# Kernel tuning notes

Measured on AMD Instinct MI355X. Metric: run time of the kernel, lower is better.

## Reference

```python
import math
import jax, jax.numpy as jnp
from jax import lax

D_MODEL = 1024
BATCH = 8
SEQ = 2048
DEPTH = 1
DEC_BATCH = 128
DEC_SEQ = 8

S5_WIDTH = D_MODEL // 2
S5_GROUP = 16
S5_GROUPS = S5_WIDTH // S5_GROUP
S5_STATE = 64
RWKV_WIDTH = D_MODEL - S5_WIDTH
RWKV_HEAD = 64
RWKV_HEADS = RWKV_WIDTH // RWKV_HEAD
W_LORA = 64
A_LORA = 64
G_LORA = 128
RWKV_COLS = 3 * RWKV_WIDTH + W_LORA + A_LORA + G_LORA
IN_COLS = S5_WIDTH + RWKV_COLS
PEER_HEADS = 8
N_KEYS = 128
N_EXPERTS = N_KEYS * N_KEYS
PEER_TOPK = 16
PEER_KEY_DIM = 128
PEER_HALF = PEER_KEY_DIM // 2
PEER_BLOCK = 128
NORM_EPS = 1e-6
GN_EPS = 64e-5


F32 = jnp.float32


def rmsnorm(x, g):
    x32 = x.astype(F32)
    return x32 * lax.rsqrt(jnp.mean(x32 * x32, axis=-1, keepdims=True) + NORM_EPS) * g.astype(F32)


def s5_mixer(u, h_re0, h_im0, a_re, a_im, log_dt, b_re, b_im, c_re, c_im, d_skip, w_glu, b_glu):
    nb, T, _ = u.shape
    u32 = u.astype(F32)
    ug = u32.reshape(nb, T, S5_GROUPS, S5_GROUP)
    dt = jnp.exp(log_dt.astype(F32))[:, None]
    lam_re, lam_im = a_re.astype(F32), a_im.astype(F32)
    mag = jnp.exp(lam_re * dt)
    ang = lam_im * dt
    lb_re, lb_im = mag * jnp.cos(ang), mag * jnp.sin(ang)
    den = lam_re * lam_re + lam_im * lam_im
    n_re, n_im = lb_re - 1.0, lb_im
    coef_re = (n_re * lam_re + n_im * lam_im) / den
    coef_im = (n_im * lam_re - n_re * lam_im) / den
    b_re32, b_im32 = b_re.astype(F32), b_im.astype(F32)
    bb_re = coef_re[..., None] * b_re32 - coef_im[..., None] * b_im32
    bb_im = coef_re[..., None] * b_im32 + coef_im[..., None] * b_re32
    bu_re = jnp.einsum('btgh,gph->tbgp', ug, bb_re)
    bu_im = jnp.einsum('btgh,gph->tbgp', ug, bb_im)
    h_re0, h_im0 = h_re0.astype(F32), h_im0.astype(F32)
    bu_re = bu_re.at[0].add(lb_re * h_re0 - lb_im * h_im0)
    bu_im = bu_im.at[0].add(lb_re * h_im0 + lb_im * h_re0)
    a_re_t = jnp.broadcast_to(lb_re, (T, 1, S5_GROUPS, S5_STATE))
    a_im_t = jnp.broadcast_to(lb_im, (T, 1, S5_GROUPS, S5_STATE))

    def combine(left, right):
        ar1, ai1, br1, bi1 = left
        ar2, ai2, br2, bi2 = right
        return (ar2 * ar1 - ai2 * ai1, ar2 * ai1 + ai2 * ar1,
                ar2 * br1 - ai2 * bi1 + br2, ar2 * bi1 + ai2 * br1 + bi2)

    _, _, hs_re, hs_im = lax.associative_scan(combine, (a_re_t, a_im_t, bu_re, bu_im), axis=0)
    y = (jnp.einsum('ghp,tbgp->btgh', c_re.astype(F32), hs_re)
         - jnp.einsum('ghp,tbgp->btgh', c_im.astype(F32), hs_im))
    y = y.reshape(nb, T, S5_WIDTH) + d_skip.astype(F32) * u32
    y = jax.nn.gelu(y, approximate=False)
    y = y * jax.nn.sigmoid(y @ w_glu + b_glu)
    return y, hs_re[-1], hs_im[-1]


def rwkv7_mixer(p, shift0, S0, mu, w0, w2, a0, a2, g2, k_k, k_a, r_k, gn_w, gn_b):
    nb, T, _ = p.shape
    p = p.astype(F32)
    p_prev = jnp.concatenate([shift0.astype(F32)[:, None, :], p[:, :-1]], axis=1)
    ps = p + (p_prev - p) * mu.astype(F32)
    o1 = RWKV_WIDTH
    r, k, v, w_lo, a_lo, g_lo = jnp.split(
        ps, [o1, 2 * o1, 3 * o1, 3 * o1 + W_LORA, 3 * o1 + W_LORA + A_LORA], axis=-1)
    w_raw = -jax.nn.softplus(-(w0 + jnp.tanh(w_lo) @ w2)) - 0.5
    decay = jnp.exp(-jnp.exp(w_raw))
    a = jax.nn.sigmoid(a0 + a_lo @ a2)
    g = jax.nn.sigmoid(g_lo) @ g2

    def heads(t):
        return t.reshape(nb, T, RWKV_HEADS, RWKV_HEAD)

    kk = heads(k * k_k)
    kk = kk / jnp.maximum(jnp.linalg.norm(kk, axis=-1, keepdims=True), 1e-12)
    k = k * (1.0 + (a - 1.0) * k_a)
    r_h, w_h, k_h, v_h, a_h = heads(r), heads(decay), heads(k), heads(v), heads(a)

    def step(S, inp):
        r_t, w_t, k_t, v_t, kk_t, a_t = inp
        sa = jnp.einsum('bhvk,bhk->bhv', S, -kk_t)
        S = (S * w_t[:, :, None, :] + sa[..., None] * (kk_t * a_t)[:, :, None, :]
             + v_t[..., None] * k_t[:, :, None, :])
        return S, jnp.einsum('bhvk,bhk->bhv', S, r_t)

    xs = (jnp.swapaxes(r_h, 0, 1), jnp.swapaxes(w_h, 0, 1), jnp.swapaxes(k_h, 0, 1),
          jnp.swapaxes(v_h, 0, 1), jnp.swapaxes(kk, 0, 1), jnp.swapaxes(a_h, 0, 1))
    S_T, y = lax.scan(step, S0.astype(F32), xs)
    y = jnp.swapaxes(y, 0, 1)
    mean = jnp.mean(y, axis=-1, keepdims=True)
    var = jnp.mean(jnp.square(y - mean), axis=-1, keepdims=True)
    y = (y - mean) * lax.rsqrt(var + GN_EPS)
    y = y * gn_w.reshape(RWKV_HEADS, RWKV_HEAD) + gn_b.reshape(RWKV_HEADS, RWKV_HEAD)
    y = y + jnp.sum(r_h * k_h * r_k, axis=-1, keepdims=True) * v_h
    y = y.reshape(nb, T, RWKV_WIDTH) * g
    return y, S_T, p[:, -1]


def peer_ffn(h, w_q, keys1, keys2, u_tab, v_tab):
    T = h.shape[0]
    n_blk = -(-T // PEER_BLOCK)
    hb = jnp.pad(h, ((0, n_blk * PEER_BLOCK - T), (0, 0))).reshape(n_blk, PEER_BLOCK, D_MODEL)
    k1 = keys1.astype(F32)
    k2 = keys2.astype(F32)

    def block(xb):
        q = (xb @ w_q).astype(F32).reshape(PEER_BLOCK, PEER_HEADS, 2, PEER_HALF)
        s1 = jnp.einsum('thd,hnd->thn', q[:, :, 0], k1)
        s2 = jnp.einsum('thd,hnd->thn', q[:, :, 1], k2)
        v1, i1 = lax.top_k(s1, PEER_TOPK)
        v2, i2 = lax.top_k(s2, PEER_TOPK)
        cand = (v1[..., :, None] + v2[..., None, :]).reshape(PEER_BLOCK, PEER_HEADS, PEER_TOPK * PEER_TOPK)
        cidx = (i1[..., :, None] * N_KEYS + i2[..., None, :]).reshape(PEER_BLOCK, PEER_HEADS, PEER_TOPK * PEER_TOPK)
        sc, pos = lax.top_k(cand, PEER_TOPK)
        idx = jnp.take_along_axis(cidx, pos, axis=-1)
        gate = jax.nn.softmax(sc, axis=-1)
        act = jax.nn.gelu(jnp.einsum('thkd,td->thk', jnp.take(u_tab, idx, axis=0), xb), approximate=False)
        return jnp.einsum('thk,thkd->td', gate * act, jnp.take(v_tab, idx, axis=0))

    return lax.map(block, hb).reshape(n_blk * PEER_BLOCK, D_MODEL)[:T]


def hybrid_layer(x, c, s5_re, s5_im, wkv, shift, prm):
    nb, T, _ = x.shape
    mod = jax.nn.silu(c.astype(F32)) @ prm["w_ada"] + prm["b_ada"]
    sh1, sc1, ga1, sh2, sc2, ga2 = jnp.split(mod[:, None, :], 6, axis=-1)
    h = rmsnorm(x, prm["norm1_g"]) * (1.0 + sc1) + sh1
    proj = h @ prm["w_in"]
    y_s5, s5_re, s5_im = s5_mixer(proj[..., :S5_WIDTH], s5_re, s5_im, prm["s5_a_re"], prm["s5_a_im"],
                                  prm["s5_log_dt"], prm["s5_b_re"], prm["s5_b_im"], prm["s5_c_re"],
                                  prm["s5_c_im"], prm["s5_d"], prm["w_glu"], prm["b_glu"])
    y_rw, wkv, shift = rwkv7_mixer(proj[..., S5_WIDTH:], shift, wkv, prm["rwkv_mu"], prm["rwkv_w0"],
                                   prm["rwkv_w2"], prm["rwkv_a0"], prm["rwkv_a2"], prm["rwkv_g2"],
                                   prm["rwkv_k_k"], prm["rwkv_k_a"], prm["rwkv_r_k"],
                                   prm["rwkv_gn_w"], prm["rwkv_gn_b"])
    x = x + ga1 * (jnp.concatenate([y_s5, y_rw], axis=-1) @ prm["w_out"])
    h = rmsnorm(x, prm["norm2_g"]) * (1.0 + sc2) + sh2
    ff = peer_ffn(h.reshape(nb * T, D_MODEL), prm["peer_w_q"], prm["peer_keys1"], prm["peer_keys2"],
                  prm["peer_u"], prm["peer_v"]).reshape(nb, T, D_MODEL)
    x = x + ga2 * ff
    return x, s5_re, s5_im, wkv, shift


def setup_inputs(seed: int = 0) -> dict:
    key = jax.random.key(seed)
    ks = iter(jax.random.split(key, 48))

    def nrm(shape, scale):
        return scale * jax.random.normal(next(ks), shape, F32)

    L = DEPTH
    d = D_MODEL
    a_im = jnp.broadcast_to(jnp.pi * jnp.arange(S5_STATE, dtype=F32), (L, S5_GROUPS, S5_STATE))
    return {
        "x_prompt": nrm((BATCH, SEQ, d), 1.0),
        "x_sample": nrm((DEC_BATCH, DEC_SEQ, d), 1.0),
        "state_s5_re": nrm((L, DEC_BATCH, S5_GROUPS, S5_STATE), 0.1),
        "state_s5_im": nrm((L, DEC_BATCH, S5_GROUPS, S5_STATE), 0.1),
        "state_wkv": nrm((L, DEC_BATCH, RWKV_HEADS, RWKV_HEAD, RWKV_HEAD), 0.1),
        "state_shift": nrm((L, DEC_BATCH, RWKV_COLS), 1.0),
        "c_prompt": nrm((BATCH, d), 1.0),
        "c_sample": nrm((DEC_BATCH, d), 1.0),
        "w_ada": nrm((L, d, 6 * d), 0.5 * d ** -0.5),
        "b_ada": nrm((L, 6 * d), 0.01),
        "norm1_g": 1.0 + nrm((L, d), 0.02),
        "norm2_g": 1.0 + nrm((L, d), 0.02),
        "w_in": nrm((L, d, IN_COLS), d ** -0.5),
        "w_out": nrm((L, S5_WIDTH + RWKV_WIDTH, d), (S5_WIDTH + RWKV_WIDTH) ** -0.5),
        "s5_a_re": -0.5 + nrm((L, S5_GROUPS, S5_STATE), 0.01),
        "s5_a_im": a_im + nrm((L, S5_GROUPS, S5_STATE), 0.01),
        "s5_log_dt": jax.random.uniform(next(ks), (L, S5_GROUPS), F32, math.log(1e-3), math.log(1e-1)),
        "s5_b_re": nrm((L, S5_GROUPS, S5_STATE, S5_GROUP), (2 * S5_GROUP) ** -0.5),
        "s5_b_im": nrm((L, S5_GROUPS, S5_STATE, S5_GROUP), (2 * S5_GROUP) ** -0.5),
        "s5_c_re": nrm((L, S5_GROUPS, S5_GROUP, S5_STATE), S5_STATE ** -0.5),
        "s5_c_im": nrm((L, S5_GROUPS, S5_GROUP, S5_STATE), S5_STATE ** -0.5),
        "s5_d": nrm((L, S5_WIDTH), 1.0),
        "w_glu": nrm((L, S5_WIDTH, S5_WIDTH), S5_WIDTH ** -0.5),
        "b_glu": nrm((L, S5_WIDTH), 0.01),
        "rwkv_mu": jax.random.uniform(next(ks), (L, RWKV_COLS), F32, 0.0, 1.0),
        "rwkv_w0": jax.random.uniform(next(ks), (L, RWKV_WIDTH), F32, -6.0, -1.0),
        "rwkv_w2": nrm((L, W_LORA, RWKV_WIDTH), 0.1),
        "rwkv_a0": nrm((L, RWKV_WIDTH), 0.1),
        "rwkv_a2": nrm((L, A_LORA, RWKV_WIDTH), 0.1),
        "rwkv_g2": nrm((L, G_LORA, RWKV_WIDTH), G_LORA ** -0.5),
        "rwkv_k_k": 0.85 + nrm((L, RWKV_WIDTH), 0.05),
        "rwkv_k_a": 1.0 + nrm((L, RWKV_WIDTH), 0.05),
        "rwkv_r_k": nrm((L, RWKV_HEADS, RWKV_HEAD), 0.1),
        "rwkv_gn_w": 1.0 + nrm((L, RWKV_WIDTH), 0.02),
        "rwkv_gn_b": nrm((L, RWKV_WIDTH), 0.01),
        "peer_w_q": nrm((L, d, PEER_HEADS * PEER_KEY_DIM), d ** -0.5),
        "peer_keys1": nrm((L, PEER_HEADS, N_KEYS, PEER_HALF), PEER_HALF ** -0.5),
# ... rest of the reference not shown
```

## Files before the change

kernel.hip:

```cpp
#include <hip/hip_runtime.h>
#include <hip/hip_cooperative_groups.h>
#include <stdint.h>
#include <stdio.h>
#include <string.h>
namespace cg = cooperative_groups;

#ifndef MULTI
#define MULTI 0
#endif
#ifndef DUP
#define DUP -1
#endif

typedef unsigned short bfu;
using bf16x8 = __attribute__((ext_vector_type(8))) short;
using f32x16 = __attribute__((ext_vector_type(16))) float;

constexpr int NTOK = 17408, NPT = 16384, NSQ = 136, DM = 1024, INC = 2304, RC = 1792;
constexpr int O_S5RE_P = 17825792, O_S5IM_P = 17842176, O_WKV_P = 17858560, O_SH_P = 18120704;
constexpr int O_S5RE_S = 18135040, O_S5IM_S = 18397184, O_WKV_S = 18659328, O_SH_S = 22853632;
constexpr float NORM_EPS = 1e-6f, GN_EPS = 64e-5f;
constexpr int NT = 256;
constexpr int LDS_BYTES = 75776;
constexpr int LDS_JOB = LDS_BYTES - 16;
// ... 120 lines not shown
  if (64 < K) gl(64);
  __syncthreads();
  const int nk = K >> 6;
  for (int kt = 0; kt < nk; ++kt) {
    const unsigned char* ldsA = lds + (kt & 1) * BUF;
    const unsigned char* ldsB = ldsA + 128 * GLD;
    if (kt + 1 < nk) st((kt + 1) & 1);
    if (kt + 2 < nk) gl((kt + 2) * 64);
#pragma unroll
    for (int s = 0; s < 4; ++s) {
      bf16x8 af[MI];
#pragma unroll
      for (int i = 0; i < MI; ++i) af[i] = *(const bf16x8*)(ldsA + (wr * (BM / 2) + i * 32 + l31) * GLD + s * 32 + lh * 16);
      const bf16x8 bf0 = *(const bf16x8*)(ldsB + (wc * 64 + l31) * GLD + s * 32 + lh * 16);
      const bf16x8 bf1 = *(const bf16x8*)(ldsB + (wc * 64 + 32 + l31) * GLD + s * 32 + lh * 16);
#pragma unroll
      for (int i = 0; i < MI; ++i) {
        acc[i][0] = __builtin_amdgcn_mfma_f32_32x32x16_bf16(af[i], bf0, acc[i][0], 0, 0, 0);
        acc[i][1] = __builtin_amdgcn_mfma_f32_32x32x16_bf16(af[i], bf1, acc[i][1], 0, 0, 0);
      }
    }
    __syncthreads();
  }
  {
    float* ct = (float*)lds;
#pragma unroll
    for (int i = 0; i < MI; ++i)
#pragma unroll
      for (int j = 0; j < 2; ++j)
#pragma unroll
        for (int r = 0; r < 16; ++r)
          ct[(wr * (BM / 2) + i * 32 + (r & 3) + 8 * (r >> 2) + 4 * lh) * 132 + wc * 64 + j * 32 + l31] = acc[i][j][r];
    __syncthreads();
#pragma unroll 4
    for (int it = 0; it < BM / 8; ++it) {
      const int idx = it * NT + tid, rl = idx >> 5, c4 = (idx & 31) * 4;
      ep(m0 + rl, n0 + c4, *(const float4*)(ct + rl * 132 + c4));
    }
  }
  __syncthreads();
}
template <class AL, class EP>
__device__ __forceinline__ void gemm_tile(int m0, int n0, int K, const bfu* __restrict__ Bt, AL al, EP ep, unsigned char* lds) {
  gemm_tile_t<128>(m0, n0, K, Bt, al, ep, lds);
}
template <class F128, class F64>
__device__ __forceinline__ void tiles_with_half_tail(int ntn, int tailm, F128 f128, F64 f64) {
  const int full = (136 - tailm) * ntn, total = full + tailm * 2 * ntn;
  for (int t = blockIdx.x; t < total; t += gridDim.x) {
    if (t < full) f128((t / ntn) * 128, (t % ntn) * 128);
    else { const int u = t - full; f64((136 - tailm) * 128 + (u / ntn) * 64, (u % ntn) * 128); }
  }
}

__device__ void phase0(const Params& p, unsigned char* lds) {
  const int tid = threadIdx.x, G = gridDim.x, gtid = blockIdx.x * NT + tid, gsz = G * NT;
  {
    const int lane = tid & 63, l31 = lane & 31, gw = gtid >> 6, nw = gsz >> 6;
    for (int rp = gw; rp < 16384; rp += nw) {
      const int r = rp * 2 + (lane >> 5);
      const bool isv = r >= 16384;
      const int row = r & 16383;
      const float4* src = (const float4*)((isv ? p.pv : p.pu) + (size_t)row * 1024 + l31 * 4);
      float x[32];
#pragma unroll
      for (int i = 0; i < 8; ++i) { const float4 v = src[i * 32]; x[i * 4] = v.x; x[i * 4 + 1] = v.y; x[i * 4 + 2] = v.z; x[i * 4 + 3] = v.w; }
      float m = 0.f;
#pragma unroll
      for (int i = 0; i < 32; ++i) m = fmaxf(m, fabsf(x[i]));
#pragma unroll
      for (int o = 16; o > 0; o >>= 1) m = fmaxf(m, __shfl_xor(m, o));
      {
        const float sc4 = m > 0.f ? 6.f / m : 1.f;
        unsigned wq[4] = {0u, 0u, 0u, 0u};
#pragma unroll
        for (int i = 0; i < 32; ++i) {
          const float a_ = fabsf(x[i]) * sc4;
          const unsigned code = (unsigned)(a_ >= 0.25f) + (unsigned)(a_ >= 0.75f) + (unsigned)(a_ >= 1.25f) + (unsigned)(a_ >= 1.75f) +
                                (unsigned)(a_ >= 2.5f) + (unsigned)(a_ >= 3.5f) + (unsigned)(a_ >= 5.f);
          wq[i >> 3] |= (code | (x[i] < 0.f ? 8u : 0u)) << (4 * (i & 7));
        }
        *(uint4*)((isv ? p.TV : p.TU) + (size_t)row * 512 + l31 * 16) = make_uint4(wq[0], wq[1], wq[2], wq[3]);
        if (l31 == 0) (isv ? p.SV : p.SU)[row] = m > 0.f ? m * (1.f / 6.f) : 1.f;
        continue;
      }
      const float sc = m > 0.f ? 7.5f / m : 1.f;
      unsigned long long w0 = 0ull, w1 = 0ull, w2 = 0ull;
#pragma unroll
      for (int i = 0; i < 32; ++i) {
        const float a_ = fminf(fabsf(x[i]) * sc, 7.5f);
        int code;
        if (a_ < 2.f) code = __float2int_rn(a_ * 8.f);
        else if (a_ < 4.f) code = 8 + __float2int_rn(a_ * 4.f);
        else code = 16 + __float2int_rn(a_ * 2.f);
        code = min(code, 31);
        const unsigned long long c6 = (unsigned long long)((unsigned)code | (x[i] < 0.f ? 32u : 0u));
        const int bit = 6 * i, wi = bit >> 6, sh = bit & 63;
        if (wi == 0) w0 |= c6 << sh; else if (wi == 1) w1 |= c6 << sh; else w2 |= c6 << sh;
        if (sh > 58) { if (wi == 0) w1 |= c6 >> (64 - sh); else if (wi == 1) w2 |= c6 >> (64 - sh); }
      }
      unsigned char* dst = p.TV + (size_t)row * 768;
      *(uint4*)(dst + l31 * 16) = make_uint4((unsigned)w0, (unsigned)(w0 >> 32), (unsigned)w1, (unsigned)(w1 >> 32));
      *(uint2*)(dst + 512 + l31 * 8) = make_uint2((unsigned)w2, (unsigned)(w2 >> 32));
      if (l31 == 0) p.SV[row] = m > 0.f ? m * (1.f / 7.5f) : 1.f;
    }
  }
  for (int i = gtid; i < 65536; i += gsz) { p.K1[i] = f2bf(p.keys1[i]); p.K2[i] = f2bf(p.keys2[i]); }
  {
    auto tr = [&](const float* __restrict__ src, bfu* __restrict__ dst, const int K, const int N) {
      for (int i = gtid; i < N * (K / 8); i += gsz) {
        const int n = i % N, k8 = i / N;
        float v[8];
#pragma unroll
        for (int j = 0; j < 8; ++j) v[j] = src[(size_t)(k8 * 8 + j) * N + n];
        *(uint4*)(dst + (size_t)n * K + k8 * 8) = make_uint4(pk2(v[0], v[1]), pk2(v[2], v[3]), pk2(v[4], v[5]), pk2(v[6], v[7]));
      }
    };
    tr(p.w_in, p.WinT, 1024, 2304);
    tr(p.w_out, p.WoutT, 1024, 1024);
    tr(p.w_q, p.WqT, 1024, 1024);
    tr(p.w_glu, p.WgluT, 512, 512);
    tr(p.w2, p.w2T, 64, 512);
    tr(p.a2, p.a2T, 64, 512);
    tr(p.g2, p.g2T, 128, 512);
  }
  for (int i = gtid; i < 2048; i += gsz) {
    const int g = i >> 6;
    const float dt = expf(p.s5ldt[g]);
    const float lre = p.s5are[i], lim = p.s5aim[i];
    const float mag = expf(lre * dt), ang = lim * dt;
    float sn, cs; sincosf(ang, &sn, &cs);
    const float lbr = mag * cs, lbi = mag * sn;
    p.lbre[i] = lbr; p.lbim[i] = lbi;
    float pr = lbr, pi = lbi;
#pragma unroll
    for (int s = 0; s < 6; ++s) { const float nr = pr * pr - pi * pi, ni = 2.f * pr * pi; pr = nr; pi = ni; }
    p.lbLre[i] = pr; p.lbLim[i] = pi;
    const float den = lre * lre + lim * lim;
    const float nre = lbr - 1.f, nim = lbi;
    const float cr = (nre * lre + nim * lim) / den, ci = (nim * lre - nre * lim) / den;
#pragma unroll
    for (int h = 0; h < 16; ++h) {
      const float br = p.s5bre[i * 16 + h], bi = p.s5bim[i * 16 + h];
      p.BBh[(g * 128 + (i & 63)) * 16 + h] = f2bf(cr * br - ci * bi);
      p.BBh[(g * 128 + 64 + (i & 63)) * 16 + h] = f2bf(cr * bi + ci * br);
    }
  }
  for (int i = gtid; i < 32 * 16 * 64; i += gsz) {
    const int gh = i >> 6, k = i & 63;
    p.CCh[gh * 128 + k] = f2bf(p.s5cre[i]);
    p.CCh[gh * 128 + 64 + k] = f2bf(-p.s5cim[i]);
  }
  {
    float* sc = (float*)lds;
    for (int it = blockIdx.x; it < 17 * 24 * 4; it += G) {
      const int kp = it & 3, slab = (it >> 2) % 24, sg = (it >> 2) / 24;
      __syncthreads();
      for (int i = tid; i < 8 * 256; i += NT) {
        const int sq = sg * 8 + (i >> 8), k = kp * 256 + (i & 255);
        const float c = sq < 8 ? p.cp[sq * 1024 + k] : p.cs[(sq - 8) * 1024 + k];
        sc[i] = c / (1.f + __expf(-c));
      }
      __syncthreads();
      const int col = slab * 256 + tid;
      float acc[8];
#pragma unroll
      for (int i = 0; i < 8; ++i) acc[i] = 0.f;
      const float* wp = p.w_ada + (size_t)(kp * 256) * 6144 + col;
#pragma unroll 4
      for (int k = 0; k < 256; k += 4) {
        float w[4];
#pragma unroll
        for (int j = 0; j < 4; ++j) w[j] = wp[(size_t)(k + j) * 6144];
#pragma unroll
        for (int i = 0; i < 8; ++i) {
          const float4 s4 = *(const float4*)(sc + i * 256 + k);
          acc[i] += s4.x * w[0] + s4.y * w[1] + s4.z * w[2] + s4.w * w[3];
        }
      }
      const float bb = kp == 0 ? p.b_ada[col] : 0.f;
#pragma unroll
      for (int i = 0; i < 8; ++i) atomicAdd(&p.mod[(size_t)(sg * 8 + i) * 6144 + col], acc[i] + bb);
    }
    __syncthreads();
  }
}

__device__ void phase1(const Params& p, unsigned char* lds) {
  const int ntile = 136 * 18;
  for (int t = blockIdx.x; t < ntile; t += gridDim.x) {
    const int mt = t / 18, nt = t % 18;
    auto al = [&](int row, int k, uint4& o0, uint4& o1, uint4& o2, uint4& o3) {
      const uint4* s_ = (const uint4*)(p.H1 + (size_t)row * 1024 + k);
      o0 = s_[0]; o1 = s_[1]; o2 = s_[2]; o3 = s_[3];
    };
    auto ep = [&](int row, int col, float4 v) {
      *(uint2*)(p.PJ + (size_t)row * INC + col) = make_uint2(pk2(v.x, v.y), pk2(v.z, v.w));
      if (col >= 512) {
        if (row < NPT) { if ((row & 2047) == 2047) *(float4*)(p.out + O_SH_P + (row >> 11) * RC + col - 512) = v; }
        else { const int r = row - NPT; if ((r & 7) == 7) *(float4*)(p.out + O_SH_S + (r >> 3) * RC + col - 512) = v; }
      }
    };
    gemm_tile(mt * 128, nt * 128, 1024, p.WinT, al, ep, lds);
  }
}

struct Cx { float r, i; };
__device__ __forceinline__ Cx cfma(const Cx a, const Cx b, const Cx c) { Cx o; o.r = a.r * b.r - a.i * b.i + c.r; o.i = a.r * b.i + a.i * b.r + c.i; return o; }
using f32x4 = __attribute__((ext_vector_type(4))) float;
constexpr int HIMG = 272;
template <int MT, bool OUT>
__device__ __forceinline__ void s5_chunk(const Params& p, const int tok0, const int nvalid, const int g, Cx (&st)[2], const int Gend,
                                         unsigned char* himg, const int lane) {
  const int c = lane & 31, half = lane >> 5;
  Cx l1[2], l2[2], l3[2], l4[2];
#pragma unroll
  for (int s = 0; s < 2; ++s) {
    const int gp = g * 64 + 32 * s + c;
    l1[s].r = p.lbre[gp]; l1[s].i = p.lbim[gp];
    const Cx z = {0.f, 0.f};
    l2[s] = cfma(l1[s], l1[s], z); l3[s] = cfma(l2[s], l1[s], z); l4[s] = cfma(l2[s], l2[s], z);
  }
  bf16x8 bfr[4];
#pragma unroll
  for (int nt = 0; nt < 4; ++nt) bfr[nt] = *(const bf16x8*)(p.BBh + ((size_t)(g * 128 + 32 * nt + c)) * 16 + 8 * half);
  bf16x8 cfr[4];
  float dsk = 0.f;
  if (OUT) {
#pragma unroll
    for (int ks = 0; ks < 4; ++ks) cfr[ks] = *(const bf16x8*)(p.CCh + ((size_t)(g * 16 + (lane & 15))) * 128 + 32 * ks + 8 * (lane >> 4));
    dsk = p.s5d[g * 16 + (lane & 15)];
  }
  Cx endst[2] = {st[0], st[1]};
#pragma unroll
  for (int mt = 0; mt < MT; ++mt) {
    bf16x8 af;
#pragma unroll
    for (int j = 0; j < 8; ++j) af[j] = 0;
    if (32 * mt + c < nvalid) af = *(const bf16x8*)(p.PJ + (size_t)(tok0 + 32 * mt + c) * INC + g * 16 + 8 * half);
#pragma unroll
    for (int s = 0; s < 2; ++s) {
      f32x16 bre, bim;
#pragma unroll
      for (int r = 0; r < 16; ++r) { bre[r] = 0.f; bim[r] = 0.f; }
      bre = __builtin_amdgcn_mfma_f32_32x32x16_bf16(af, bfr[s], bre, 0, 0, 0);
      bim = __builtin_amdgcn_mfma_f32_32x32x16_bf16(af, bfr[2 + s], bim, 0, 0, 0);
      Cx e[4], pe[4];
#pragma unroll
      for (int q = 0; q < 4; ++q) {
        Cx x; x.r = bre[4 * q]; x.i = bim[4 * q];
#pragma unroll
        for (int i = 1; i < 4; ++i) { Cx b_; b_.r = bre[4 * q + i]; b_.i = bim[4 * q + i]; x = cfma(l1[s], x, b_); bre[4 * q + i] = x.r; bim[4 * q + i] = x.i; }
        e[q] = x;
      }
#pragma unroll
      for (int q = 0; q < 4; ++q) { pe[q].r = __shfl_xor(e[q].r, 32); pe[q].i = __shfl_xor(e[q].i, 32); }
      Cx carry = st[s];
      Cx cin[4];
#pragma unroll
      for (int q = 0; q < 4; ++q) {
        const Cx ee = half ? pe[q] : e[q];
        const Cx eo = half ? e[q] : pe[q];
        const Cx cin_e = carry;
        carry = cfma(l4[s], carry, ee);
        if (8 * mt + 2 * q == Gend) endst[s] = carry;
        const Cx cin_o = carry;
        carry = cfma(l4[s], carry, eo);
        if (8 * mt + 2 * q + 1 == Gend) endst[s] = carry;
        cin[q] = half ? cin_o : cin_e;
      }
      st[s] = carry;
      if (OUT) {
        bfu* hi16 = (bfu*)himg;
#pragma unroll
        for (int q = 0; q < 4; ++q)
#pragma unroll
          for (int i = 0; i < 4; ++i) {
            const Cx lp = i == 0 ? l1[s] : (i == 1 ? l2[s] : (i == 2 ? l3[s] : l4[s]));
            Cx b_; b_.r = bre[4 * q + i]; b_.i = bim[4 * q + i];
            const Cx h = cfma(lp, cin[q], b_);
            const int tl = i + 8 * q + 4 * half;
            hi16[tl * (HIMG / 2) + 32 * s + c] = f2bf(h.r);
            hi16[tl * (HIMG / 2) + 64 + 32 * s + c] = f2bf(h.i);
          }
      }
    }
    if (OUT) {
      __builtin_amdgcn_wave_barrier();
#pragma unroll
      for (int rt = 0; rt < 2; ++rt) {
        f32x4 acc = {0.f, 0.f, 0.f, 0.f};
#pragma unroll
        for (int ks = 0; ks < 4; ++ks) {
          const bf16x8 a_ = *(const bf16x8*)(himg + (16 * rt + (lane & 15)) * HIMG + (32 * ks + 8 * (lane >> 4)) * 2);
          acc = __builtin_amdgcn_mfma_f32_16x16x32_bf16(a_, cfr[ks], acc, 0, 0, 0);
        }
#pragma unroll
        for (int r = 0; r < 4; ++r) {
          const int t = 32 * mt + 16 * rt + 4 * (lane >> 4) + r;
          if (t < nvalid) {
            const float u = bf2f(p.PJ[(size_t)(tok0 + t) * INC + g * 16 + (lane & 15)]);
            p.Y5[(size_t)(tok0 + t) * 512 + g * 16 + (lane & 15)] = gelu_(acc[r] + dsk * u);
          }
        }
      }
      __builtin_amdgcn_wave_barrier();
    }
  }
  st[0] = endst[0]; st[1] = endst[1];
}
__device__ void s5_pass_a(const Params& p) {
  const int lane = threadIdx.x & 63, gw = (blockIdx.x * NT + threadIdx.x) >> 6, nw = (gridDim.x * NT) >> 6;
  for (int job = gw; job < 8 * 32 * 32; job += nw) {
    const int c = job & 31, g = (job >> 5) & 31, b = job >> 10;
    Cx st[2] = {{0.f, 0.f}, {0.f, 0.f}};
    s5_chunk<2, false>(p, b * 2048 + c * 64, 64, g, st, 15, nullptr, lane);
    if (lane < 32) {
      float* e = p.E + (size_t)job * 128;
      e[lane] = st[0].r; e[32 + lane] = st[1].r; e[64 + lane] = st[0].i; e[96 + lane] = st[1].i;
    }
  }
}
__device__ void s5_job_c(const Params& p, int bj, bool prompt, unsigned char* lds) {
  const int lane = threadIdx.x & 63, wid = threadIdx.x >> 6;
  unsigned char* himg = lds + wid * (32 * HIMG);
  const int job = bj * 4 + wid;
  const int cc = lane & 31;
  if (prompt) {
    const int c = job & 31, g = (job >> 5) & 31, b = job >> 10;
    Cx L64[2], st[2];
#pragma unroll
    for (int s = 0; s < 2; ++s) { const int gp = g * 64 + 32 * s + cc; L64[s].r = p.lbLre[gp]; L64[s].i = p.lbLim[gp]; st[s].r = 0.f; st[s].i = 0.f; }
    const float* e = p.E + (size_t)(job - c) * 128;
    for (int j = 0; j < c; ++j) {
      Cx e0, e1;
// ... 186 lines not shown
        pv_[0] = bflo(qv.x); pv_[1] = bfhi(qv.x); pv_[2] = bflo(qv.y); pv_[3] = bfhi(qv.y);
      }
      const float c_r[4] = {bflo(cr.x), bfhi(cr.x), bflo(cr.y), bfhi(cr.y)};
      const float c_k[4] = {bflo(ck.x), bfhi(ck.x), bflo(ck.y), bfhi(ck.y)};
      const float c_v[4] = {bflo(cv.x), bfhi(cv.x), bflo(cv.y), bfhi(cv.y)};
      const float ld4[4] = {bflo(ldv.x), bfhi(ldv.x), bflo(ldv.y), bfhi(ldv.y)};
      const float aa4[4] = {bflo(aav.x), bfhi(aav.x), bflo(aav.y), bfhi(aav.y)};
      float r4[4], kx4[4], v4[4], w4[4], kk4[4];
      float ssq = 0.f, bon = 0.f;
#pragma unroll
      for (int j = 0; j < 4; ++j) {
        r4[j] = c_r[j] + (pr[j] - c_r[j]) * mur[j];
        const float kx = c_k[j] + (pk_[j] - c_k[j]) * muk[j];
        v4[j] = c_v[j] + (pv_[j] - c_v[j]) * muv[j];
        w4[j] = __expf(ld4[j]);
        kk4[j] = kx * kkc[j];
        ssq += kk4[j] * kk4[j];
        kx4[j] = kx * (1.f + (aa4[j] - 1.f) * kac[j]);
        bon += r4[j] * kx4[j] * rkc[j];
      }
      ssq = red_lpr<16>(ssq); bon = red_lpr<16>(bon);
      const float inv = rsqrtf(fmaxf(ssq, 1e-24f));
      __syncthreads();
      if (act) {
        *(float4*)(Lr + tt * 64 + k4) = make_float4(r4[0], r4[1], r4[2], r4[3]);
        *(float4*)(Lw + tt * 64 + k4) = make_float4(w4[0], w4[1], w4[2], w4[3]);
        *(float4*)(Lk + tt * 64 + k4) = make_float4(kx4[0], kx4[1], kx4[2], kx4[3]);
        *(float4*)(Lkk + tt * 64 + k4) = make_float4(kk4[0] * inv, kk4[1] * inv, kk4[2] * inv, kk4[3] * inv);
        *(float4*)(Lb + tt * 64 + k4) = make_float4(kk4[0] * inv * aa4[0], kk4[1] * inv * aa4[1], kk4[2] * inv * aa4[2], kk4[3] * inv * aa4[3]);
        *(float4*)(Lv + tt * 64 + k4) = make_float4(v4[0], v4[1], v4[2], v4[3]);
        (rg == 0 ? p.BON : p.BONX)[(size_t)tok * 8 + h] = bon;
      }
    }
    __syncthreads();
    if (PROMPT) store_y(max(c0 - 16, 0), Lyp0 + (par ^ 1) * (16 * NT));
    gload(c0 + 32, cr, ck, cv, qr, qk, qv, ldv, aav);
    {
      auto ldvec = [&](int s, int j) -> RwVec {
        RwVec v;
        const int o = s * 64 + kq * KPL + j * 4;
        v.w = *(const float4*)(Lw + o); v.kk = *(const float4*)(Lkk + o); v.b = *(const float4*)(Lb + o);
        v.k = *(const float4*)(Lk + o); v.r = *(const float4*)(Lr + o);
        return v;
      };
      RwVec cur[NV];
      float vcur;
#pragma unroll
      for (int j = 0; j < NV; ++j) cur[j] = ldvec(0, j);
      vcur = Lv[grow];
      for (int s = 0; s < nst; ++s) {
        RwVec nxt[NV];
        float vnx;
#pragma unroll
        for (int j = 0; j < NV; ++j) nxt[j] = ldvec(s + 1, j);
        vnx = Lv[(s + 1) * 64 + grow];
        float sa0 = 0.f, sa1 = 0.f;
#pragma unroll
        for (int j = 0; j < NV; ++j) {
          sa0 += S[j * 4] * cur[j].kk.x; sa1 += S[j * 4 + 1] * cur[j].kk.y;
          sa0 += S[j * 4 + 2] * cur[j].kk.z; sa1 += S[j * 4 + 3] * cur[j].kk.w;
        }
        float tq[KPL];
#pragma unroll
        for (int j = 0; j < NV; ++j) {
          tq[j * 4] = S[j * 4] * cur[j].w.x + vcur * cur[j].k.x;
          tq[j * 4 + 1] = S[j * 4 + 1] * cur[j].w.y + vcur * cur[j].k.y;
          tq[j * 4 + 2] = S[j * 4 + 2] * cur[j].w.z + vcur * cur[j].k.z;
          tq[j * 4 + 3] = S[j * 4 + 3] * cur[j].w.w + vcur * cur[j].k.w;
        }
        float sa = -red_lpr<LPR>(sa0 + sa1);
        float y0 = 0.f, y1 = 0.f;
#pragma unroll
        for (int j = 0; j < NV; ++j) {
          S[j * 4] = tq[j * 4] + sa * cur[j].b.x;
          S[j * 4 + 1] = tq[j * 4 + 1] + sa * cur[j].b.y;
          S[j * 4 + 2] = tq[j * 4 + 2] + sa * cur[j].b.z;
          S[j * 4 + 3] = tq[j * 4 + 3] + sa * cur[j].b.w;
          y0 += S[j * 4] * cur[j].r.x; y1 += S[j * 4 + 1] * cur[j].r.y;
          y0 += S[j * 4 + 2] * cur[j].r.z; y1 += S[j * 4 + 3] * cur[j].r.w;
        }
        Lyp[(s * ROWS + row) * LPR + kq] = y0 + y1;
#pragma unroll
        for (int j = 0; j < NV; ++j) cur[j] = nxt[j];
        vcur = vnx;
      }
    }
  };
  gload(0, Acr, Ack, Acv, Aqr, Aqk, Aqv, Ald, Aaa);
  gload(16, Bcr, Bck, Bcv, Bqr, Bqk, Bqv, Bld, Baa);
  for (int c0 = 0; c0 < T; c0 += 32) {
    process(c0, 0, Acr, Ack, Acv, Aqr, Aqk, Aqv, Ald, Aaa);
    if (PROMPT) process(c0 + 16, 1, Bcr, Bck, Bcv, Bqr, Bqk, Bqv, Bld, Baa);
  }
  __syncthreads();
  {
    const int lastc = ((T - 1) >> 4) << 4;
    store_y(lastc, Lyp0 + ((lastc >> 4) & 1) * (16 * NT));
  }
  {
    float* so = p.out + (prompt ? O_WKV_P + (((size_t)sq * 8 + h) * 64 + grow) * 64 : O_WKV_S + (((size_t)(sq - 8) * 8 + h) * 64 + grow) * 64) + kq * KPL;
#pragma unroll
    for (int j = 0; j < NV; ++j) ((float4*)so)[j] = make_float4(S[j * 4], S[j * 4 + 1], S[j * 4 + 2], S[j * 4 + 3]);
  }
  __syncthreads();
}
__device__ void rwkv_post(const Params& p) {
  const int tid = threadIdx.x;
  const int h = (tid >> 4) & 7, kg = tid & 15, k4 = kg * 4, hc = h * 64 + k4;
  float muv[4], gnw[4], gnb[4];
#pragma unroll
  for (int j = 0; j < 4; ++j) { muv[j] = p.mu[1024 + hc + j]; gnw[j] = p.gn_w[hc + j]; gnb[j] = p.gn_b[hc + j]; }
  for (int it = blockIdx.x; it < NTOK / 2; it += gridDim.x) {
    const int tok = it * 2 + (tid >> 7);
    const int t = t_of(tok);
    const bfu* pc = p.PJ + (size_t)tok * INC + 512 + 1024 + hc;
    const uint2 cv = *(const uint2*)pc;
    float pv_[4];
    if (t == 0) {
      if (tok < NPT) { pv_[0] = pv_[1] = pv_[2] = pv_[3] = 0.f; }
      else { const float* s0 = p.shift0 + (size_t)(sq_of(tok) - 8) * RC + 1024 + hc; pv_[0] = s0[0]; pv_[1] = s0[1]; pv_[2] = s0[2]; pv_[3] = s0[3]; }
    } else {
      const uint2 qv = *(const uint2*)(pc - INC);
      pv_[0] = bflo(qv.x); pv_[1] = bfhi(qv.x); pv_[2] = bflo(qv.y); pv_[3] = bfhi(qv.y);
    }
    const float c_v[4] = {bflo(cv.x), bfhi(cv.x), bflo(cv.y), bfhi(cv.y)};
    float* yp = p.out + (size_t)tok * 1024 + 512 + hc;
    const float4 y4 = *(const float4*)yp;
    const float mean = red_lpr<16>(y4.x + y4.y + y4.z + y4.w) * (1.f / 64.f);
    const float dd[4] = {y4.x - mean, y4.y - mean, y4.z - mean, y4.w - mean};
    const float rstd = rsqrtf(red_lpr<16>(dd[0] * dd[0] + dd[1] * dd[1] + dd[2] * dd[2] + dd[3] * dd[3]) * (1.f / 64.f) + GN_EPS);
    const float bon = p.BON[(size_t)tok * 8 + h];
    const uint2 gv = *(const uint2*)(p.GG + (size_t)tok * 512 + hc);
    const float g4[4] = {bflo(gv.x), bfhi(gv.x), bflo(gv.y), bfhi(gv.y)};
    float o4[4];
#pragma unroll
    for (int j = 0; j < 4; ++j) {
      const float v = c_v[j] + (pv_[j] - c_v[j]) * muv[j];
      o4[j] = (dd[j] * rstd * gnw[j] + gnb[j] + bon * v) * g4[j];
    }
    *(uint2*)(p.CAT + (size_t)tok * 1024 + 512 + hc) = make_uint2(pk2(o4[0], o4[1]), pk2(o4[2], o4[3]));
  }
}

#ifndef P3MODE
#define P3MODE 0
#endif
__device__ void phase3(const Params& p, unsigned char* lds, int cw = 0, int mode = 0) {
  volatile int* jb = (volatile int*)(lds + LDS_JOB);
  for (;;) {
    __syncthreads();
    if (threadIdx.x == 0) *jb = (int)atomicAdd(&p.bar[cw], 1u);
    __syncthreads();
    const int j = *jb;
    if (j >= 4352) break;
    if (j < 256) { if (mode != 1) rwkv_job<16, true>(p, j >> 5, (j >> 2) & 7, j & 3, lds); }
    else if (j < 2304) { if (mode != 2) s5_job_c(p, j - 256, true, lds); }
    else if (j < 3328) { const int q = j - 2304; if (mode != 1) rwkv_job<4, false>(p, 8 + (q >> 3), q & 7, 0, lds); }
    else { if (mode != 2) s5_job_c(p, j - 3328, false, lds); }
  }
}

__device__ void phase4a(const Params& p, unsigned char* lds) {
  rwkv_post(p);
  {
    auto al = [&](int row, int k, uint4& o0, uint4& o1, uint4& o2, uint4& o3) {
      const float4* s = (const float4*)(p.Y5 + (size_t)row * 512 + k);
      auto one = [&](int i) -> uint4 { const float4 a = s[i * 2], b = s[i * 2 + 1]; return make_uint4(pk2(a.x, a.y), pk2(a.z, a.w), pk2(b.x, b.y), pk2(b.z, b.w)); };
      o0 = one(0); o1 = one(1); o2 = one(2); o3 = one(3);
    };
    auto ep = [&](int row, int col, float4 v) {
      const float4 y = *(const float4*)(p.Y5 + (size_t)row * 512 + col), bg = *(const float4*)(p.b_glu + col);
      *(uint2*)(p.CAT + (size_t)row * 1024 + col) = make_uint2(pk2(y.x * sigmoidf_(v.x + bg.x), y.y * sigmoidf_(v.y + bg.y)), pk2(y.z * sigmoidf_(v.z + bg.z), y.w * sigmoidf_(v.w + bg.w)));
    };
    tiles_with_half_tail(4, 8, [&](int m0, int n0) { gemm_tile_t<128>(m0, n0, 512, p.WgluT, al, ep, lds); },
                         [&](int m0, int n0) { gemm_tile_t<64>(m0, n0, 512, p.WgluT, al, ep, lds); });
  }
}
__device__ void phase4b(const Params& p, unsigned char* lds) {
  auto al = [&](int row, int k, uint4& o0, uint4& o1, uint4& o2, uint4& o3) {
    const uint4* s_ = (const uint4*)(p.CAT + (size_t)row * 1024 + k);
    o0 = s_[0]; o1 = s_[1]; o2 = s_[2]; o3 = s_[3];
  };
  auto ep = [&](int row, int col, float4 v) {
    const int sq = sq_of(row);
    const float4 x = *(const float4*)(xrow(p, row) + col), g = *(const float4*)(p.mod + (size_t)sq * 6144 + 2048 + col);
    *(float4*)(p.X1 + (size_t)row * 1024 + col) = make_float4(x.x + g.x * v.x, x.y + g.y * v.y, x.z + g.z * v.z, x.w + g.w * v.w);
  };
  tiles_with_half_tail(8, 8, [&](int m0, int n0) { gemm_tile_t<128>(m0, n0, 1024, p.WoutT, al, ep, lds); },
                       [&](int m0, int n0) { gemm_tile_t<64>(m0, n0, 1024, p.WoutT, al, ep, lds); });
}
template <bool FROMX>
__device__ void norm_rows(const Params& p, const float* __restrict__ gsrc, int sh_off, bfu* __restrict__ dst) {
  const int lane = threadIdx.x & 63, gw = (blockIdx.x * NT + threadIdx.x) >> 6, nw = (gridDim.x * NT) >> 6;
  for (int tok = gw; tok < NTOK; tok += nw) {
    const float* xr = FROMX ? xrow(p, tok) : p.X1 + (size_t)tok * 1024;
    const float* md = p.mod + (size_t)sq_of(tok) * 6144 + sh_off;
    float4 v[4];
    float s = 0.f;
#pragma unroll
    for (int i = 0; i < 4; ++i) { const float4 a = *(const float4*)(xr + lane * 16 + i * 4); v[i] = a; s += a.x * a.x + a.y * a.y + a.z * a.z + a.w * a.w; }
#pragma unroll
    for (int o = 32; o > 0; o >>= 1) s += __shfl_xor(s, o);
    const float rs = rsqrtf(s * (1.f / 1024.f) + NORM_EPS);
    float f[16];
#pragma unroll
    for (int i = 0; i < 4; ++i) {
      const int k = lane * 16 + i * 4;
      const float4 g4 = *(const float4*)(gsrc + k), sh = *(const float4*)(md + k), sc = *(const float4*)(md + 1024 + k);
      const float4 a = v[i];
      f[i * 4 + 0] = a.x * rs * g4.x * (1.f + sc.x) + sh.x;
      f[i * 4 + 1] = a.y * rs * g4.y * (1.f + sc.y) + sh.y;
      f[i * 4 + 2] = a.z * rs * g4.z * (1.f + sc.z) + sh.z;
      f[i * 4 + 3] = a.w * rs * g4.w * (1.f + sc.w) + sh.w;
    }
    uint4* d = (uint4*)(dst + (size_t)tok * 1024 + lane * 16);
    d[0] = make_uint4(pk2(f[0], f[1]), pk2(f[2], f[3]), pk2(f[4], f[5]), pk2(f[6], f[7]));
    d[1] = make_uint4(pk2(f[8], f[9]), pk2(f[10], f[11]), pk2(f[12], f[13]), pk2(f[14], f[15]));
  }
}
__device__ void phase0b(const Params& p) { norm_rows<true>(p, p.n1g, 0, p.H1); }
__device__ void phase5a(const Params& p) { norm_rows<false>(p, p.n2g, 3072, p.H2); }
__device__ void phase5b(const Params& p, unsigned char* lds) {
  auto al = [&](int row, int k, uint4& o0, uint4& o1, uint4& o2, uint4& o3) {
    const uint4* s = (const uint4*)(p.H2 + (size_t)row * 1024 + k);
    o0 = s[0]; o1 = s[1]; o2 = s[2]; o3 = s[3];
  };
  auto ep = [&](int row, int col, float4 v) { *(uint2*)(p.Q + (size_t)row * 1024 + col) = make_uint2(pk2(v.x, v.y), pk2(v.z, v.w)); };
  tiles_with_half_tail(8, 8, [&](int m0, int n0) { gemm_tile_t<128>(m0, n0, 1024, p.WqT, al, ep, lds); },
                       [&](int m0, int n0) { gemm_tile_t<64>(m0, n0, 1024, p.WqT, al, ep, lds); });
}

__device__ __forceinline__ void ins16(float (&L)[16], float x) {
#pragma unroll
  for (int j = 0; j < 16; ++j) { const float hi = fmaxf(L[j], x); x = fminf(L[j], x); L[j] = hi; }
}
__device__ __forceinline__ void ce_desc(float& a, float& b) { const float hi = fmaxf(a, b), lo = fminf(a, b); a = hi; b = lo; }
__device__ __forceinline__ void sort16_desc(float (&a)[16]) {
#pragma unroll
  for (int k = 2; k <= 16; k <<= 1)
#pragma unroll
    for (int j = k >> 1; j > 0; j >>= 1)
#pragma unroll
      for (int i = 0; i < 16; ++i) {
        const int l = i ^ j;
        if (l > i) {
          if ((i & k) == 0) ce_desc(a[i], a[l]);
          else ce_desc(a[l], a[i]);
        }
      }
}
__device__ __forceinline__ void merge16_desc(float (&L)[16], const float (&T)[16]) {
#pragma unroll
  for (int i = 0; i < 16; ++i) L[i] = fmaxf(L[i], T[15 - i]);
#pragma unroll
  for (int j = 8; j > 0; j >>= 1)
#pragma unroll
    for (int i = 0; i < 16; ++i) { const int l = i ^ j; if (l > i) ce_desc(L[i], L[l]); }
}
__device__ __forceinline__ void peer_side_top16(const Params& p, const bfu* __restrict__ keys, int tok, int h, int side, int lane, float (&L)[16]) {
  const int l31 = lane & 31, lh = lane >> 5;
  bf16x8 bq[4];
#pragma unroll
  for (int ks = 0; ks < 4; ++ks) bq[ks] = *(const bf16x8*)(p.Q + (size_t)tok * 1024 + h * 128 + side * 64 + ks * 16 + lh * 8);
#pragma unroll
  for (int nt = 0; nt < 4; ++nt) {
    f32x16 acc;
#pragma unroll
    for (int r = 0; r < 16; ++r) acc[r] = 0.f;
#pragma unroll
    for (int ks = 0; ks < 4; ++ks) {
      const bf16x8 ak = *(const bf16x8*)(keys + ((size_t)(h * 128 + nt * 32 + l31)) * 64 + ks * 16 + lh * 8);
      acc = __builtin_amdgcn_mfma_f32_32x32x16_bf16(ak, bq[ks], acc, 0, 0, 0);
    }
    float V[16];
#pragma unroll
    for (int r = 0; r < 16; ++r) {
      const unsigned n = (unsigned)(nt * 32 + (r & 3) + 8 * (r >> 2)) + 4u * (unsigned)lh;
      V[r] = __uint_as_float((__float_as_uint(acc[r]) & ~127u) | n);
    }
    sort16_desc(V);
    if (nt == 0) {
#pragma unroll
      for (int j = 0; j < 16; ++j) L[j] = V[j];
    } else merge16_desc(L, V);
  }
  float P[16];
#pragma unroll
  for (int j = 0; j < 16; ++j) P[j] = __shfl_xor(L[j], 32);
  merge16_desc(L, P);
}
__device__ void phase6(const Params& p, unsigned char* lds) {
  const int tid = threadIdx.x, lane = tid & 63, wid = tid >> 6;
  unsigned char* ib = lds + wid * (64 * 36);
  const int gw = (blockIdx.x * NT + tid) >> 6, nw = (gridDim.x * NT) >> 6;
  for (int job = gw; job < (NTOK / 32) * 8; job += nw) {
    const int tile = job >> 3, h = job & 7;
    const int tok = tile * 32 + (lane & 31);
    float L1[16], L2[16];
    peer_side_top16(p, p.K1, tok, h, 0, lane, L1);
    peer_side_top16(p, p.K2, tok, h, 1, lane, L2);
    {
      unsigned* iw = (unsigned*)(ib + lane * 36);
#pragma unroll
      for (int q = 0; q < 4; ++q) {
        iw[q] = (__float_as_uint(L1[q * 4]) & 127u) | ((__float_as_uint(L1[q * 4 + 1]) & 127u) << 8) | ((__float_as_uint(L1[q * 4 + 2]) & 127u) << 16) | ((__float_as_uint(L1[q * 4 + 3]) & 127u) << 24);
        iw[4 + q] = (__float_as_uint(L2[q * 4]) & 127u) | ((__float_as_uint(L2[q * 4 + 1]) & 127u) << 8) | ((__float_as_uint(L2[q * 4 + 2]) & 127u) << 16) | ((__float_as_uint(L2[q * 4 + 3]) & 127u) << 24);
      }
    }
    float C[16];
    {
      auto cand = [&](int i, int j) -> float {
// ... 278 lines not shown
```

Baseline: 1.383 ms.

## Use MFMA for adaLN modulation GEMM and split phase3 job queue

Rewrites the adaLN conditioning projection (silu(c) times w_ada) from a scalar fp32 FMA loop into bf16 MFMA 32x32x16 tiles. All 136 conditioning rows are staged in LDS as bf16 and the K dimension is split into 8 slices that are combined by atomic adds. This cuts the passes over w_ada and uses the matrix cores, at the cost of rounding the weights and activations to bf16. Phase3 also now drains the RWKV prompt jobs from one counter before moving to a second counter for the S5 and sample jobs, which changes the dynamic scheduling order and assumes bar[cw+1] is reset.

```diff
diff --git a/kernel.hip b/kernel.hip
--- a/kernel.hip
+++ b/kernel.hip
@@ -296,35 +296,50 @@
     p.CCh[gh * 128 + 64 + k] = f2bf(-p.s5cim[i]);
   }
   {
-    float* sc = (float*)lds;
-    for (int it = blockIdx.x; it < 17 * 24 * 4; it += G) {
-      const int kp = it & 3, slab = (it >> 2) % 24, sg = (it >> 2) / 24;
+    bfu* sa = (bfu*)lds;
+    const int lane = tid & 63, wid = tid >> 6, l31 = lane & 31, lh = lane >> 5;
+    for (int it = blockIdx.x; it < 48 * 8; it += G) {
+      const int slab = it >> 3, kp = it & 7;
       __syncthreads();
-      for (int i = tid; i < 8 * 256; i += NT) {
-        const int sq = sg * 8 + (i >> 8), k = kp * 256 + (i & 255);
-        const float c = sq < 8 ? p.cp[sq * 1024 + k] : p.cs[(sq - 8) * 1024 + k];
-        sc[i] = c / (1.f + __expf(-c));
+      for (int i = tid; i < 160 * 128; i += NT) {
+        const int r = i >> 7, k = i & 127;
+        float v = 0.f;
+        if (r < 136) { const float c = r < 8 ? p.cp[r * 1024 + kp * 128 + k] : p.cs[(r - 8) * 1024 + kp * 128 + k]; v = c / (1.f + __expf(-c)); }
+        sa[r * 136 + k] = f2bf(v);
       }
       __syncthreads();
-      const int col = slab * 256 + tid;
-      float acc[8];
-#pragma unroll
-      for (int i = 0; i < 8; ++i) acc[i] = 0.f;
-      const float* wp = p.w_ada + (size_t)(kp * 256) * 6144 + col;
-#pragma unroll 4
-      for (int k = 0; k < 256; k += 4) {
-        float w[4];
-#pragma unroll
-        for (int j = 0; j < 4; ++j) w[j] = wp[(size_t)(k + j) * 6144];
-#pragma unroll
-        for (int i = 0; i < 8; ++i) {
-          const float4 s4 = *(const float4*)(sc + i * 256 + k);
-          acc[i] += s4.x * w[0] + s4.y * w[1] + s4.z * w[2] + s4.w * w[3];
-        }
-      }
-      const float bb = kp == 0 ? p.b_ada[col] : 0.f;
-#pragma unroll
-      for (int i = 0; i < 8; ++i) atomicAdd(&p.mod[(size_t)(sg * 8 + i) * 6144 + col], acc[i] + bb);
+      const int n0 = slab * 128 + wid * 32;
+      f32x16 acc[5];
+#pragma unroll
+      for (int m = 0; m < 5; ++m)
+#pragma unroll
+        for (int r = 0; r < 16; ++r) acc[m][r] = 0.f;
+#pragma unroll 2
+      for (int ks = 0; ks < 8; ++ks) {
+        const float* wp = p.w_ada + (size_t)(kp * 128 + ks * 16 + lh * 8) * 6144 + n0 + l31;
+        float bw[8];
+#pragma unroll
+        for (int j = 0; j < 8; ++j) bw[j] = wp[(size_t)j * 6144];
+        bf16x8 bfr;
+#pragma unroll
+        for (int j = 0; j < 8; ++j) bfr[j] = (short)f2bf(bw[j]);
+#pragma unroll
+        for (int m = 0; m < 5; ++m) {
+          const bf16x8 af = *(const bf16x8*)((const unsigned char*)sa + (m * 32 + l31) * 272 + (ks * 16 + lh * 8) * 2);
+          acc[m] = __builtin_amdgcn_mfma_f32_32x32x16_bf16(af, bfr, acc[m], 0, 0, 0);
+        }
+      }
+      const float bb = kp == 0 ? p.b_ada[n0 + l31] : 0.f;
+      float* mp = p.mod + (size_t)(4 * lh) * 6144 + n0 + l31;
+#pragma unroll
+      for (int m = 0; m < 5; ++m) {
+#pragma unroll
+        for (int r = 0; r < 16; ++r) {
+          const int row0 = m * 32 + (r & 3) + 8 * (r >> 2);
+          if (row0 + 4 * lh < 136) atomicAdd(mp + row0 * 6144, acc[m][r] + bb);
+          if ((r & 3) == 3) __builtin_amdgcn_sched_barrier(0);
+        }
+      }
     }
     __syncthreads();
   }
@@ -817,11 +832,18 @@
     if (threadIdx.x == 0) *jb = (int)atomicAdd(&p.bar[cw], 1u);
     __syncthreads();
     const int j = *jb;
-    if (j >= 4352) break;
-    if (j < 256) { if (mode != 1) rwkv_job<16, true>(p, j >> 5, (j >> 2) & 7, j & 3, lds); }
-    else if (j < 2304) { if (mode != 2) s5_job_c(p, j - 256, true, lds); }
-    else if (j < 3328) { const int q = j - 2304; if (mode != 1) rwkv_job<4, false>(p, 8 + (q >> 3), q & 7, 0, lds); }
-    else { if (mode != 2) s5_job_c(p, j - 3328, false, lds); }
+    if (j >= 256) break;
+    if (mode != 1) rwkv_job<16, true>(p, j >> 5, (j >> 2) & 7, j & 3, lds);
+  }
+  for (;;) {
+    __syncthreads();
+    if (threadIdx.x == 0) *jb = (int)atomicAdd(&p.bar[cw + 1], 1u);
+    __syncthreads();
+    const int j = *jb;
+    if (j >= 4096) break;
+    if (j < 2048) { if (mode != 2) s5_job_c(p, j, true, lds); }
+    else if (j < 3072) { const int q = j - 2048; if (mode != 1) rwkv_job<4, false>(p, 8 + (q >> 3), q & 7, 0, lds); }
+    else { if (mode != 2) s5_job_c(p, j - 3072, false, lds); }
   }
 }
 
```

Result: faster. 1.333 ms, median of 2 (-3.7%).
